# Optimization experiments

Measured on AMD Instinct MI355X. Metric: run time of the kernel, lower is better.

Reference implementation:

```python
import jax, jax.numpy as jnp
from jax import lax

D_MODEL = 1024
BATCH = 2
SEQ = 8192
DEPTH = 2
DEC_BATCH = 32
DEC_SEQ = 4
PAST_LEN = 8192
PAGE_SIZE = 128

N_A_LAYERS = DEPTH // 2
N_B_LAYERS = DEPTH - N_A_LAYERS
GDN_HEADS = 8
GDN_DK = 128
GDN_DV = 128
GDN_QK_DIM = GDN_HEADS * GDN_DK
GDN_V_DIM = GDN_HEADS * GDN_DV
GDN_CONV_DIM = 2 * GDN_QK_DIM + GDN_V_DIM
GDN_PROJ = GDN_CONV_DIM + GDN_V_DIM + 2 * GDN_HEADS
CONV_W = 4
GDN_CHUNK = 64
NSA_HEADS = 16
NSA_KV_HEADS = 4
NSA_HPG = NSA_HEADS // NSA_KV_HEADS
NSA_DH = D_MODEL // NSA_HEADS
CMP_BLOCK = 32
CMP_STRIDE = 16
CMP_HIDDEN = NSA_DH
SEL_BLOCK = 64
N_SEL = 16
WINDOW = 512
Q_BLOCK = 128
NSA_QG = NSA_HEADS * NSA_DH + 3 * NSA_HEADS
NSA_KV_PROJ = 6 * NSA_KV_HEADS * NSA_DH
PEER_HEADS = 8
PEER_DQ = 256
PEER_HALF = PEER_DQ // 2
N_KEYS = 128
N_EXPERTS = N_KEYS * N_KEYS
PEER_TOPK = 16
PEER_TOKEN_BLOCK = 128
EPS = 1e-6
NEG = -1e30
BIG = 1e30


def rmsnorm(x, gain):
    xf = x.astype(jnp.float32)
    y = xf * lax.rsqrt(jnp.mean(xf * xf, axis=-1, keepdims=True) + EPS)
    return (y * gain.astype(jnp.float32)).astype(x.dtype)


def l2norm(x):
    xf = x.astype(jnp.float32)
    return xf * lax.rsqrt(jnp.sum(xf * xf, axis=-1, keepdims=True) + EPS)


def masked_softmax(s, mask):
    s = jnp.where(mask, s, NEG)
    m = jnp.max(s, axis=-1, keepdims=True)
    p = jnp.exp(s - m) * mask
    return p / jnp.maximum(jnp.sum(p, axis=-1, keepdims=True), 1e-30)


def alibi_slopes():
    h = jnp.arange(1, NSA_HEADS + 1, dtype=jnp.float32)
    return jnp.exp2(-8.0 * h / NSA_HEADS).reshape(NSA_KV_HEADS, NSA_HPG)


def short_conv(u, buf0, w):
    L = u.shape[1]
    buf = jnp.concatenate([buf0.astype(u.dtype), u], axis=1)
    y = sum(buf[:, i:i + L] * w[i] for i in range(CONV_W))
    return jax.nn.silu(y), buf[:, L:]


def gated_delta_rule(q, k, v, g, beta, s0):
    Bsz, L, H, DK = q.shape
    C = GDN_CHUNK if L % GDN_CHUNK == 0 else L
    n = L // C

    def chunks(t):
        t = t.reshape((Bsz, n, C, H) + t.shape[3:])
        return jnp.moveaxis(t, (1, 3), (0, 2))

    qc, kc, vc, gc, bc = chunks(q), chunks(k), chunks(v), chunks(g), chunks(beta)
    gcum = jnp.cumsum(gc, axis=-1)
    idx = jnp.arange(C)
    lower = idx[:, None] >= idx[None, :]
    strict = idx[:, None] > idx[None, :]
    diff = gcum[..., :, None] - gcum[..., None, :]
    decay = jnp.where(lower, jnp.exp(jnp.where(lower, diff, 0.0)), 0.0)
    kb = kc * bc[..., None]
    a_mat = jnp.where(strict, jnp.einsum('nbhik,nbhjk->nbhij', kb, kc) * decay, 0.0)
    eye = jnp.eye(C, dtype=jnp.float32)
    t_mat = lax.linalg.triangular_solve(eye + a_mat, jnp.broadcast_to(eye, a_mat.shape),
                                        left_side=True, lower=True, unit_diagonal=True)
    u = t_mat @ (vc * bc[..., None])
    w = t_mat @ (kb * jnp.exp(gcum)[..., None])
    qk = jnp.where(lower, jnp.einsum('nbhik,nbhjk->nbhij', qc, kc) * decay, 0.0)

    def step(S, xs):
        q_i, k_i, u_i, w_i, g_i, qk_i = xs
        v_new = u_i - w_i @ S
        o = (q_i * jnp.exp(g_i)[..., None]) @ S + qk_i @ v_new
        g_last = g_i[..., -1]
        k_dec = k_i * jnp.exp(g_last[..., None] - g_i)[..., None]
        S = S * jnp.exp(g_last)[..., None, None] + jnp.einsum('bhck,bhcv->bhkv', k_dec, v_new)
        return S, o

    S, o = lax.scan(step, s0, (qc, kc, u, w, gcum, qk))
    o = jnp.moveaxis(o, (0, 2), (1, 3)).reshape(Bsz, L, H, v.shape[-1])
    return o, S


def gdn_mixer(h, s0, conv0, w_in, conv_w, a_log, dt_bias, o_gain, w_out):
    B, L, _ = h.shape
    proj = h @ w_in
    qkv, conv_state = short_conv(proj[..., :GDN_CONV_DIM], conv0, conv_w)
    z = proj[..., GDN_CONV_DIM:GDN_CONV_DIM + GDN_V_DIM].reshape(B, L, GDN_HEADS, GDN_DV)
    a = proj[..., GDN_CONV_DIM + GDN_V_DIM:GDN_CONV_DIM + GDN_V_DIM + GDN_HEADS].astype(jnp.float32)
    b = proj[..., GDN_CONV_DIM + GDN_V_DIM + GDN_HEADS:].astype(jnp.float32)
    q = l2norm(qkv[..., :GDN_QK_DIM].reshape(B, L, GDN_HEADS, GDN_DK)) * (GDN_DK ** -0.5)
    k = l2norm(qkv[..., GDN_QK_DIM:2 * GDN_QK_DIM].reshape(B, L, GDN_HEADS, GDN_DK))
    v = qkv[..., 2 * GDN_QK_DIM:].reshape(B, L, GDN_HEADS, GDN_DV).astype(jnp.float32)
    g = -jnp.exp(a_log.astype(jnp.float32)) * jax.nn.softplus(a + dt_bias.astype(jnp.float32))
    beta = jax.nn.sigmoid(b)
    o, s_new = gated_delta_rule(q, k, v, g, beta, s0.astype(jnp.float32))
    o = rmsnorm(o, o_gain) * jax.nn.silu(z.astype(jnp.float32))
    return o.reshape(B, L, GDN_V_DIM).astype(h.dtype) @ w_out, s_new, conv_state


def peer(h, w_q, sub_keys, u, v):
    shape = h.shape
    flat = h.reshape(-1, D_MODEL)
    n = flat.shape[0]
    blk = PEER_TOKEN_BLOCK
    nb = -(-n // blk)
    flat = jnp.pad(flat, ((0, nb * blk - n), (0, 0))).reshape(nb, blk, D_MODEL)

    def block(hb):
        q = (hb @ w_q).reshape(blk, PEER_HEADS, 2, PEER_HALF)
        s = jnp.einsum('thpd,hpkd->thpk', q, sub_keys, preferred_element_type=jnp.float32)
        s1, i1 = lax.top_k(s[:, :, 0], PEER_TOPK)
        s2, i2 = lax.top_k(s[:, :, 1], PEER_TOPK)
        cand = (s1[..., :, None] + s2[..., None, :]).reshape(blk, PEER_HEADS, PEER_TOPK * PEER_TOPK)
        cidx = (i1[..., :, None] * N_KEYS + i2[..., None, :]).reshape(blk, PEER_HEADS, PEER_TOPK * PEER_TOPK)
        top_s, pos = lax.top_k(cand, PEER_TOPK)
        eidx = jnp.take_along_axis(cidx, pos, axis=-1)
        gate = jax.nn.softmax(top_s, axis=-1)
        ue = u[eidx]
        ve = v[eidx]
        act = jax.nn.gelu(jnp.einsum('td,thkd->thk', hb, ue, preferred_element_type=jnp.float32))
        return jnp.einsum('thk,thkd->td', (gate * act).astype(ve.dtype), ve,
                          preferred_element_type=jnp.float32)

    out = lax.map(block, flat).reshape(nb * blk, D_MODEL)[:n]
    return out.reshape(shape).astype(h.dtype)


def shared_kv_rows(x, kv_ln, kv_w, k_gain):
    B, L, _ = x.shape
    kv = (rmsnorm(x, kv_ln) @ kv_w).reshape(B, L, 6, NSA_KV_HEADS, NSA_DH)
    k_sel = rmsnorm(kv[:, :, 2], k_gain[1])
    k_win = rmsnorm(kv[:, :, 4], k_gain[2])
    rows = jnp.stack([kv[:, :, 0], kv[:, :, 1], k_sel, kv[:, :, 3]], axis=2)
    win = jnp.stack([k_win, kv[:, :, 5]], axis=2)
    return rows, win


def compress(seq, w1, pe, w2):
    B, T, G, Dh = seq.shape
    n_chunk = T // CMP_STRIDE
    c = seq[:, :n_chunk * CMP_STRIDE].reshape(B, n_chunk, CMP_STRIDE, G, Dh)
    first = jnp.einsum('bcrgd,rdh->bcgh', c, w1[:CMP_STRIDE])
    second = jnp.einsum('bcrgd,rdh->bcgh', c, w1[CMP_STRIDE:])
    pe_term = jnp.einsum('rd,rdh->h', pe, w1)
    hid = jax.nn.gelu(first[:, :-1] + second[:, 1:] + pe_term)
    return jnp.einsum('bcgh,hd->bcgd', hid, w2)


def nsa_context(rows, win_all, win_pos0, q_block, band_len, k_gain, phi_w1, phi_pe, phi_w2):
    B, T = rows.shape[:2]
    k_cmp = rmsnorm(compress(rows[:, :, 0], phi_w1[0], phi_pe[0], phi_w2[0]), k_gain[0])
    v_cmp = compress(rows[:, :, 1], phi_w1[1], phi_pe[1], phi_w2[1])
    n_cmp = k_cmp.shape[1]
    cmp_start = jnp.arange(n_cmp, dtype=jnp.int32) * CMP_STRIDE
    cmp_end = cmp_start + CMP_BLOCK - 1
    n_sel = -(-T // SEL_BLOCK)
    sel = jnp.pad(rows[:, :, 2:], ((0, 0), (0, n_sel * SEL_BLOCK - T), (0, 0), (0, 0), (0, 0)))
    sel = sel.reshape(B, n_sel, SEL_BLOCK, 2, NSA_KV_HEADS, NSA_DH).transpose(3, 0, 4, 1, 2, 5)
    sel_start = jnp.arange(n_sel, dtype=jnp.int32) * SEL_BLOCK
    overlap = ((cmp_start[:, None] < sel_start[None, :] + SEL_BLOCK)
               & (cmp_end[:, None] >= sel_start[None, :])).astype(jnp.float32)
    return (k_cmp, v_cmp, cmp_end, sel[0], sel[1], overlap,
            win_all[:, :, 0], win_all[:, :, 1], win_pos0, q_block, band_len)


def nsa_mixer(h, pos0, ctx, w_qg, q_gain, w_out):
    k_cmp, v_cmp, cmp_end, k_sel, v_sel, overlap, k_win, v_win, win_pos0, q_block, band_len = ctx
    B, L, _ = h.shape
    G, HPG, DH = NSA_KV_HEADS, NSA_HPG, NSA_DH
    nb = L // q_block
    proj = h @ w_qg
    q = rmsnorm(proj[..., :NSA_HEADS * DH].reshape(B, L, G, HPG, DH), q_gain)
    gates = jax.nn.sigmoid(proj[..., NSA_HEADS * DH:].astype(jnp.float32)).reshape(B, L, 3, G, HPG)
    q_b = q.reshape(B, nb, q_block, G, HPG, DH).swapaxes(0, 1)
    g_b = gates.reshape(B, nb, q_block, 3, G, HPG).swapaxes(0, 1)
    t_b = (pos0 + jnp.arange(L, dtype=jnp.int32)).reshape(nb, q_block)
    starts = jnp.arange(nb, dtype=jnp.int32) * q_block
    slopes = alibi_slopes()[None, None, :, :, None]
    n_sel = k_sel.shape[2]
    k_top = min(N_SEL, n_sel)
    blk_ids = jnp.arange(n_sel, dtype=jnp.int32)
    bi = jnp.arange(B)[:, None, None, None]
    gi = jnp.arange(G)[None, None, :, None]
    scale = NSA_DH ** -0.5

    def block(args):
        qq, gg, tt, st = args
        dist_c = (tt[:, None] - cmp_end[None, :]).astype(jnp.float32)
        s_c = jnp.einsum('bqgnd,bcgd->bqgnc', qq, k_cmp, preferred_element_type=jnp.float32) * scale
        s_c = s_c - slopes * dist_c[None, :, None, None, :]
        p_c = masked_softmax(s_c, (dist_c >= 0)[None, :, None, None, :])
        o_c = jnp.einsum('bqgnc,bcgd->bqgnd', p_c.astype(v_cmp.dtype), v_cmp,
                         preferred_element_type=jnp.float32)
        imp = jnp.einsum('bqgnc,cj->bqgj', p_c, overlap)
        cur = tt // SEL_BLOCK
        forced = ((blk_ids[None] == 0) | (blk_ids[None] == cur[:, None])
# ... rest of the reference not shown
```

## Files before the change

kernel.hip:

```cpp
#include <hip/hip_runtime.h>
#include <cstdio>
#include <cstdint>

constexpr int DM = 1024, PB = 2, PT = 8192, SB = 32, SL = 4, PAST = 8192, PAGE = 128;
constexpr int MP = PB * PT;
constexpr int MS = SB * SL;
constexpr int MTOK = MP + MS;
constexpr int GH = 8, GDK = 128, GDV = 128, GCONV = 3072, GPROJ = 4112, CHUNK = 64, NCH = PT / CHUNK;
constexpr int NH = 16, NG = 4, HPG = 4, DH = 64, NQG = 1072, NKV = 1536, NKVQ = 2816, NKVQ_REAL = 2608;
constexpr int WINDOW = 512, NSELP = 128, NSELS = 129, NCMP = 511;
constexpr int PEH = 8, PEDQ = 256, PEHALF = 128, NKEYS = 128, NEXP = 16384, PETOP = 16;
constexpr int NPAGES = PAST / PAGE;
constexpr float EPS = 1e-6f;

constexpr size_t O_YP = 0;
constexpr size_t O_YS = O_YP + (size_t)MP * DM;
constexpr size_t O_KVP = O_YS + (size_t)MS * DM;
constexpr size_t O_WINP = O_KVP + (size_t)MP * 1024;
constexpr size_t O_GDNP = O_WINP + (size_t)PB * 512 * 512;
constexpr size_t O_CONVP = O_GDNP + (size_t)PB * GH * 128 * 128;
constexpr size_t O_KVS = O_CONVP + (size_t)PB * 3 * GCONV;
constexpr size_t O_WINS = O_KVS + (size_t)MS * 1024;
constexpr size_t O_GDNS = O_WINS + (size_t)SB * 512 * 512;
constexpr size_t O_CONVS = O_GDNS + (size_t)SB * GH * 128 * 128;
// ... 406 lines not shown
        return frsq((((s0.x + s0.y) + (s0.z + s0.w)) + ((s1.x + s1.y) + (s1.z + s1.w))) * (1.f / DM) + EPS); }
    __device__ __forceinline__ void e8(int row, int col, f32x4 a, f32x4 b) const {
        if (col < NKVQ_REAL) { const float rs = rstd(row); a = a * rs; b = b * rs; *(v4u*)(O + (size_t)row * NKVQ + col) = (v4u){pk2(a.x, a.y), pk2(a.z, a.w), pk2(b.x, b.y), pk2(b.z, b.w)}; }
    }
    __device__ __forceinline__ void e4(int row, int col, f32x4 a) const {
        if (col < NKVQ_REAL) { a = a * rstd(row); *(v2u*)(O + (size_t)row * NKVQ + col) = (v2u){pk2(a.x, a.y), pk2(a.z, a.w)}; }
    }
};

template <class Fn>
__device__ __forceinline__ void skinny_gemm(Frame& F, const bf16* A, const bf16* Bt, int N, int row_base, const Fn& fn) {
    const int fr = F.lane & 15, fq = F.lane >> 4;
    const int nun = N / 16;
    for (int u = F.bid; u < nun; u += F.G) {
        const bf16* ap = Bt + (size_t)(u * 16 + fr) * DM + fq * 8;
        const bf16* bp = A + (size_t)(F.wave * 16 + fr) * DM + fq * 8;
        f32x4 acc = {0.f, 0.f, 0.f, 0.f};
#pragma unroll 8
        for (int ks = 0; ks < 32; ++ks) acc = MFMA16(ld8(ap + ks * 32), ld8(bp + ks * 32), acc);
        fn.e4(row_base + F.wave * 16 + fr, u * 16 + 4 * fq, acc);
    }
}

template <class Fn>
__device__ __forceinline__ void gemm_all(Frame& F, const bf16* A, const bf16* Bt, int N, const Fn& fn) {
    pg8::Gemm g{A, Bt, MP, N, DM}; pg8::StaticOrder S; S.init(MP, N, F.G, F.bid);
    pg8::EpiFn<Fn> E{fn};
    pg8::gemm_phase<pg8::EpiFn<Fn>, pg8::StaticOrder, true, true>(F.lds, g, S, E);
    skinny_gemm(F, A + (size_t)MP * DM, Bt, N, MP, fn);
}

__device__ __forceinline__ void p0_transpose_item(const float* W, int N, bf16* WT, int row_off, const float* gain, LAS float* scr, int item, int lane) {
    const int nblk = (N + 31) / 32, kb = item / nblk, nb = item % nblk, k0 = 64 * kb, n0 = 32 * nb;
#pragma unroll 8
    for (int i = 0; i < 32; ++i) { const int kk = 2 * i + (lane >> 5); const int n = n0 + (lane & 31);
        float v = 0.f; if (n < N) { v = W[(size_t)(k0 + kk) * N + n]; if (gain) v *= gain[k0 + kk]; }
        scr[kk * 33 + (lane & 31)] = v; }
    LDS_WAIT(); asm volatile("" ::: "memory");
    const int c = lane & 7;
#pragma unroll
    for (int j = 0; j < 4; ++j) { const int n = (lane >> 3) + 8 * j; const LAS float* s = scr + (8 * c) * 33 + n;
        v4u o; o.x = pk2(s[0 * 33], s[1 * 33]); o.y = pk2(s[2 * 33], s[3 * 33]); o.z = pk2(s[4 * 33], s[5 * 33]); o.w = pk2(s[6 * 33], s[7 * 33]);
        if (n0 + n < N) *(v4u*)(WT + (size_t)(row_off + n0 + n) * DM + k0 + 8 * c) = o; }
    LDS_WAIT(); asm volatile("" ::: "memory");
}
__device__ __forceinline__ void rms_row_to_bf16(const float* xrow, bf16* orow, int lane) {
    const f32x4* xr = (const f32x4*)xrow + lane;
    f32x4 v[4]; float s = 0.f;
#pragma unroll
    for (int j = 0; j < 4; ++j) { v[j] = xr[64 * j]; s += (v[j].x * v[j].x + v[j].y * v[j].y) + (v[j].z * v[j].z + v[j].w * v[j].w); }
    const float rstd = frsq(wave_sum(s) * (1.f / DM) + EPS);
    v2u* o8 = (v2u*)orow + lane;
#pragma unroll
    for (int j = 0; j < 4; ++j) { v2u w; w.x = pk2(v[j].x * rstd, v[j].y * rstd); w.y = pk2(v[j].z * rstd, v[j].w * rstd); o8[64 * j] = w; }
}
__device__ __forceinline__ void rms_row_to_bf16_i8(const float* xrow, bf16* orow, unsigned* o8row, float* hs, int lane) {
    const f32x4* xr = (const f32x4*)xrow + lane;
    f32x4 v[4]; float s = 0.f, mx = 0.f;
#pragma unroll
    for (int j = 0; j < 4; ++j) { v[j] = xr[64 * j]; s += (v[j].x * v[j].x + v[j].y * v[j].y) + (v[j].z * v[j].z + v[j].w * v[j].w);
        mx = fmaxf(mx, fmaxf(fmaxf(fabsf(v[j].x), fabsf(v[j].y)), fmaxf(fabsf(v[j].z), fabsf(v[j].w)))); }
    const float rstd = frsq(wave_sum(s) * (1.f / DM) + EPS);
    mx = fmaxf(mx, dpp_f<DPP_XOR1>(mx)); mx = fmaxf(mx, dpp_f<DPP_XOR2>(mx)); mx = fmaxf(mx, dpp_f<DPP_HMIR>(mx)); mx = fmaxf(mx, dpp_f<DPP_MIR>(mx)); mx = x32_max(x16_max(mx));
    const float hmax = fmaxf(mx * rstd, 1e-20f), qs = 127.f * frcp(hmax);
    if (lane == 0) *hs = hmax * (1.f / 127.f);
    v2u* o16 = (v2u*)orow + lane;
#pragma unroll
    for (int j = 0; j < 4; ++j) { const f32x4 y = v[j] * rstd; v2u w; w.x = pk2(y.x, y.y); w.y = pk2(y.z, y.w); o16[64 * j] = w; o8row[lane + 64 * j] = pk_i8(y * qs); }
}
__device__ __forceinline__ const float* xin_row(Frame& F, int row) { return row < MP ? FIN(0) + (size_t)row * DM : FIN(1) + (size_t)(row - MP) * DM; }

__device__ __forceinline__ void peer_tables_to_fp8(Frame& F, size_t thr, size_t nthr, size_t lo = 0, size_t hi = (size_t)2 * NEXP * DM / 8) {
    const size_t gt = thr, NGT = nthr;
        for (int t = 0; t < 2; ++t) { const f32x4* src = (const f32x4*)FIN(27 + t); v2u* dst = (v2u*)WSP(unsigned char, t == 0 ? WS_PU : WS_PV); const float* pln = FIN(24);
            for (size_t i0 = lo + gt; i0 < hi; i0 += (size_t)4 * NGT) {
                f32x4 a[4], b[4];
#pragma unroll
                for (int u = 0; u < 4; ++u) { const size_t i = i0 + (size_t)u * NGT; if (i < hi) { a[u] = src[2 * i]; b[u] = src[2 * i + 1]; } }
#pragma unroll
                for (int u = 0; u < 4; ++u) { const size_t i = i0 + (size_t)u * NGT; if (i < hi) {
                    if (t == 0) { const float* gp = pln + ((i >> 21) << 10) + ((i & 127) << 3); a[u] = a[u] * *(const f32x4*)gp * 32.f; b[u] = b[u] * *(const f32x4*)(gp + 4) * 32.f; }
                    else { a[u] = a[u] * 16.f; b[u] = b[u] * 16.f; }
                    int w0, w1;
                    if (t == 0) { w0 = (int)pk_i8(a[u] * 19.f); w1 = (int)pk_i8(b[u] * 19.f); }
                    else { w0 = __builtin_amdgcn_cvt_pk_fp8_f32(a[u].x, a[u].y, 0, false); w0 = __builtin_amdgcn_cvt_pk_fp8_f32(a[u].z, a[u].w, w0, true);
                           w1 = __builtin_amdgcn_cvt_pk_fp8_f32(b[u].x, b[u].y, 0, false); w1 = __builtin_amdgcn_cvt_pk_fp8_f32(b[u].z, b[u].w, w1, true); }
                    dst[((((i >> 21) * 8 + ((i & 127) >> 4)) * (size_t)NEXP + ((i >> 7) & (NEXP - 1))) << 4) + (i & 15)] = (v2u){(unsigned)w0, (unsigned)w1}; } } } }
}

constexpr int FD_BUF = 16384;
__device__ __forceinline__ void fs_direct_task(Frame& F, int task) {
    int lane_ = F.lane; asm volatile("" : "+v"(lane_));
    const int lane = lane_, w = F.wave, fr = lane & 15, fq = lane >> 4, kv = w >> 2, g = w & 3, bs = task >> 4, c0 = (task & 15) * 32;
    LAS unsigned char* L = F.lds; asm volatile("" : "+v"(L));
    const float* cache = FIN(2); const int* pt = (const int*)FIN(6) + bs * NPAGES;
    const float* base[2];
#pragma unroll
    for (int nt = 0; nt < 2; ++nt) { const int t0 = 16 * (c0 + 16 * nt + fr); base[nt] = cache + ((size_t)pt[t0 >> 7] * PAGE + (t0 & 127)) * 1024 + kv * 256 + g * 64 + 8 * fq; }
    const bf16* wsrc[2]; int wdst[2];
#pragma unroll
    for (int q = 0; q < 2; ++q) { const int item = F.tid + 512 * q, kvw = item >> 9, n = (item >> 2) & 127, kq = item & 3;
// ... 14 lines not shown
        FD_WSTORE((buf) ^ 1); FD_WLOAD((ks) + 2); \
        __syncthreads(); } while (0)
#define FD_ROW(S, r) do { bf16x8 b0_[2], b1_[2]; _Pragma("unroll") for (int nt_ = 0; nt_ < 2; ++nt_) { b0_[nt_] = cvt8(S[nt_][0], S[nt_][1]); b1_[nt_] = cvt8(S[nt_][2], S[nt_][3]); } \
        FD_DATA(S, (r) + 2); \
        FD_KSTEP(b0_, 2 * (r), 0); FD_KSTEP(b1_, 2 * (r) + 1, 1); } while (0)
    FD_WLOAD(0); FD_WSTORE(0); FD_WLOAD(1); FD_DATA(S0, 0); FD_DATA(S1, 1);
    __syncthreads();
#pragma unroll 1
    for (int r = 0; r < 16; r += 2) { FD_ROW(S0, r); FD_ROW(S1, r + 1); }
#undef FD_KSTEP
#undef FD_ROW
#undef FD_DATA
#undef FD_WLOAD
#undef FD_WSTORE
    bf16* fs = WSP(bf16, WS_FS) + ((size_t)(bs * 4 + g) * 512 + c0 + fr) * 256 + kv * 128 + 4 * fq;
#pragma unroll
    for (int nt = 0; nt < 2; ++nt)
#pragma unroll
        for (int mt = 0; mt < 8; ++mt) *(v2u*)(fs + (size_t)nt * 16 * 256 + 16 * mt) = (v2u){pk2(acc[nt][mt][0], acc[nt][mt][1]), pk2(acc[nt][mt][2], acc[nt][mt][3])};
    __syncthreads();
}

__device__ __forceinline__ void p0_prologue(Frame& F) {
    LAS float* scr = (LAS float*)(F.lds + F.wave * 16384);
    const int gw = F.bid * 8 + F.wave, NGW = F.G * 8;
    const int gt = F.bid * 512 + F.tid, NGT = F.G * 512;
    {
        constexpr int I_IN = 128 * 16, I_OA = 32 * 16, I_KV = 48 * 16, I_QG = 34 * 16, I_OB = 32 * 16, I_PQ = 64 * 16;
        constexpr int NITEMS = I_IN + I_OA + I_KV + I_QG + I_OB + 2 * I_PQ;
        for (int it = gw; it < NITEMS; it += NGW) {
            int r = it;
            if (r < I_IN) {
                const int kb = r / 128, nb = r % 128, k0 = 64 * kb, n0 = 32 * nb; const float* W = FIN(8); const float* gain = FIN(7);
#pragma unroll 8
                for (int i = 0; i < 32; ++i) { const int kk = 2 * i + (F.lane >> 5); scr[kk * 33 + (F.lane & 31)] = W[(size_t)(k0 + kk) * GPROJ + n0 + (F.lane & 31)] * gain[k0 + kk]; }
                LDS_WAIT(); asm volatile("" ::: "memory");
                const int c = F.lane & 7;
#pragma unroll
                for (int j = 0; j < 4; ++j) { const int n = (F.lane >> 3) + 8 * j; const LAS float* s = scr + (8 * c) * 33 + n;
                    v4u o; o.x = pk2(s[0 * 33], s[1 * 33]); o.y = pk2(s[2 * 33], s[3 * 33]); o.z = pk2(s[4 * 33], s[5 * 33]); o.w = pk2(s[6 * 33], s[7 * 33]);
                    *(v4u*)(WSP(bf16, WS_WIN_T) + (size_t)(n0 + n) * DM + k0 + 8 * c) = o; }
                LDS_WAIT(); asm volatile("" ::: "memory");
                continue; }
            r -= I_IN;
            if (r < I_OA) { p0_transpose_item(FIN(13), 1024, WSP(bf16, WS_WOA_T), 0, nullptr, scr, r, F.lane); continue; } r -= I_OA;
            if (r < I_KV) { p0_transpose_item(FIN(15), NKV, WSP(bf16, WS_WKVQ_T), 0, FIN(14), scr, r, F.lane); continue; } r -= I_KV;
            if (r < I_QG) { p0_transpose_item(FIN(21), NQG, WSP(bf16, WS_WKVQ_T), NKV, FIN(20), scr, r, F.lane); continue; } r -= I_QG;
            if (r < I_OB) { p0_transpose_item(FIN(23), 1024, WSP(bf16, WS_WOB_T), 0, nullptr, scr, r, F.lane); continue; } r -= I_OB;
            if (r < I_PQ) { p0_transpose_item(FIN(25), 2048, WSP(bf16, WS_WPQ_T), 0, FIN(24), scr, r, F.lane); continue; } r -= I_PQ;
            p0_transpose_item(FIN(25) + (size_t)1024 * 2048, 2048, WSP(bf16, WS_WPQ_T) + (size_t)2048 * 1024, 0, FIN(24) + 1024, scr, r, F.lane);
        }
        for (int i = gt; i < (NKVQ - NKVQ_REAL) * DM / 8; i += NGT) ((v4u*)(WSP(bf16, WS_WKVQ_T) + (size_t)NKVQ_REAL * DM))[i] = (v4u){0u, 0u, 0u, 0u};
        for (int i = gt; i < 16 * 1024; i += NGT) { const int j = i >> 10, k = i & 1023; WSP(float, WS_WAB)[i] = FIN(7)[k] * FIN(8)[(size_t)k * GPROJ + 4096 + j]; }
    }
    for (int m = gw; m < MTOK; m += NGW) rms_row_to_bf16(xin_row(F, m), WSP(bf16, WS_XNA) + (size_t)m * DM, F.lane);
    {
        if (F.G != 256) peer_tables_to_fp8(F, (size_t)gt, (size_t)NGT);
        const f32x4* sk = (const f32x4*)FIN(26); v4u* dk = (v4u*)WSP(bf16, WS_SUBK);
        for (int i = gt; i < 2 * 8 * 2 * 128 * 128 / 8; i += NGT) { const f32x4 a = sk[2 * i], b = sk[2 * i + 1]; v4u w; w.x = pk2(a.x, a.y); w.y = pk2(a.z, a.w); w.z = pk2(b.x, b.y); w.w = pk2(b.z, b.w); dk[i] = w; }
    }
    for (int i = gt; i < 2 * 64 * 2048; i += NGT) { const int kv = i >> 17, hh = (i >> 11) & 63, k = i & 2047;
        WSP(bf16, WS_W1T)[i] = (bf16)f2bf(FIN(17)[((size_t)kv * 2048 + k) * 64 + hh]); }
    for (int i = gt; i < 2 * 4 * 2 * 64 * 8; i += NGT) { const int e = i & 7, ln = (i >> 3) & 63, sx = (i >> 9) & 1, dt = (i >> 10) & 3, kv = i >> 12, fr_ = ln & 15, fq_ = ln >> 4;
        WSP(bf16, WS_W2F)[i] = (bf16)f2bf(FIN(19)[((size_t)kv * 64 + 16 * (2 * sx + (e >> 2)) + 4 * fq_ + (e & 3)) * 64 + 16 * dt + fr_]); }
    for (int it = gw; it < 128; it += NGW) { const int kv = it >> 6, h = it & 63; float s = 0.f;
        for (int k = F.lane; k < 2048; k += 64) s += FIN(18)[(size_t)kv * 2048 + k] * FIN(17)[((size_t)kv * 2048 + k) * 64 + h];
        s = wave_sum(s); if (F.lane == 0) WSP(float, WS_PETERM)[it] = s; }
    {
        bf16* wbd = WSP(bf16, WS_W1BD);
        for (int i = gt; i < 256 * 2048; i += NGT) { const int n = i >> 11, col = i & 2047, kv = n >> 7, sec = (n >> 6) & 1, hh = n & 63;
            float v = 0.f; if ((col >> 10) == kv) { const int k = col & 1023, r = (k >> 6) + 16 * sec, d = k & 63; v = FIN(17)[(((size_t)kv * 32 + r) * 64 + d) * 64 + hh]; }
            wbd[i] = (bf16)f2bf(v); }
    }
    {
        const f32x4* src = (const f32x4*)FIN(3); f32x4* dst = (f32x4*)(F.out + O_WINS);
        const int per_b = 508 * 512 / 4;
        for (int i = gt; i < SB * per_b; i += NGT) { const int b = i / per_b, r = i % per_b; dst[(size_t)b * (512 * 512 / 4) + r] = src[(size_t)b * (512 * 512 / 4) + 4 * 512 / 4 + r]; }
    }
    for (int i = gt; i < SB * NG * 544 * 64; i += NGT) {
        const int d = i & 63, r = (i >> 6) % 544, bg = (i >> 6) / 544, g = bg & 3, b = bg >> 2;
        if (r < 512) { const float* cw = FIN(3) + (((size_t)b * 512 + r) * 2) * 256 + g * 64 + d;
            WSP(bf16, WS_SKWIN)[i] = (bf16)f2bf(cw[0]);
            WSP(bf16, WS_SVWINT)[((size_t)bg * 64 + d) * 544 + r] = (bf16)f2bf(cw[256]); }
        else if (r >= 516) { WSP(bf16, WS_SKWIN)[i] = 0; WSP(bf16, WS_SVWINT)[((size_t)bg * 64 + d) * 544 + r] = 0; }
    }
}

constexpr int P2_QS = 0, P2_KS = 17408, P2_KBGT = 34816, P2_VBT = 53248, P2_AM = 71680, P2_TB = 89088, P2_G = 98304, P2_TF = 99328, P2_XF = 116736;
// ... 647 lines not shown
          for (int j = 0; j < 8; ++j) p9_axpy16(A[j], cj[j], o); }
        P9_GATHER(A, nia);
        { const float cj[8] = {P9V_C(8), P9V_C(9), P9V_C(10), P9V_C(11), P9V_C(12), P9V_C(13), P9V_C(14), P9V_C(15)};
#pragma unroll
          for (int j = 0; j < 8; ++j) p9_axpy16(B[j], cj[j], o); }
#undef P9V_C
        const bool g0b = lane & 8;
        float q[8], r[4], sv[2];
#pragma unroll
        for (int i = 0; i < 8; ++i) { const float keep = g0b ? o[i].y : o[i].x, send = g0b ? o[i].x : o[i].y; q[i] = keep + dpp_f<DPP_ROR8>(send); }
#pragma unroll
        for (int i = 0; i < 4; ++i) r[i] = swapsum16(q[2 * i], q[2 * i + 1]);
#pragma unroll
        for (int i = 0; i < 2; ++i) sv[i] = swapsum32(r[2 * i], r[2 * i + 1]);
        const float y0 = x0 + sv[0], y1 = x1 + sv[1];
        if (mode == 0) {
            float* xs = xsb + (size_t)t * DM; xs[0] = y0; xs[8] = y1;
            bf16* xn = WSP(bf16, WS_XNA) + (size_t)t * DM + eoff; xn[0] = (bf16)f2bf(y0); xn[8] = (bf16)f2bf(y1);
            const float ss = wave_sum(y0 * y0 + y1 * y1);
            if (lane == 0) WSP(float, WS_SSQ)[(size_t)t * 8 + slice] = ss;
        } else {
            float* y = (t < MP ? F.out + O_YP + (size_t)t * DM : F.out + O_YS + (size_t)(t - MP) * DM) + eoff;
            y[0] = y0; y[8] = y1;
        }
        if (!more) break;
        t = tn; ia = nia; ib = nib; g0 = ng0; g1 = ng1; x0 = nx0; x1 = nx1;
#pragma unroll
        for (int x = 0; x < 8; ++x) pw[x] = npw[x];
    }
#undef P9V_META
}
#undef P9_GATHER

constexpr float QSCALE = 0.125f * 1.4426950408889634f;
constexpr int PP_VT = 0;
__device__ __forceinline__ float rms64(float v) { return frsq(wave_sum(v * v) * (1.f / 64.f) + EPS); }

__device__ __forceinline__ void pp_q_row(Frame& F, int row, const bf16* kvq, const float qg) {
    const int lane = F.lane;
    bf16* qn = WSP(bf16, WS_QN) + (size_t)row * 1024;
#pragma unroll 4
    for (int hd = 0; hd < 16; ++hd) { const float v = bf2f(kvq[NKV + hd * 64 + lane]); qn[hd * 64 + lane] = (bf16)f2bf(v * rms64(v) * qg); }
    if (lane < 48) WSP(float, WS_GATES)[(size_t)row * 48 + lane] = sigmoid_f(bf2f(kvq[NKV + 1024 + lane]));
}
__device__ __forceinline__ f32x4 rms64x4(f32x4 v) { const float ss = row_sum16((v.x * v.x + v.y * v.y) + (v.z * v.z + v.w * v.w)); return v * (frsq(ss * (1.f / 64.f) + EPS)); }
__device__ __forceinline__ v2u pk4(f32x4 v) { return (v2u){pk2(v.x, v.y), pk2(v.z, v.w)}; }
__device__ __forceinline__ void pp_prompt_tile(Frame& F, int unit) {
    const int lane = F.lane, w = F.wave, b = unit >> 7, t0 = (unit & 127) * 64, g = lane >> 4, d4 = (lane & 15) * 4;
    LAS unsigned char* L = F.lds; asm volatile("" : "+v"(L));
    LAS bf16* vt = (LAS bf16*)(L + PP_VT);
    const f32x4 kg1 = *(const f32x4*)(FIN(16) + 64 + d4), kg2 = *(const f32x4*)(FIN(16) + 128 + d4), qg = *(const f32x4*)(FIN(22) + d4) * QSCALE;
    v2u nv[6], nq[4], ngl;
#define PP_FETCH(rr_) do { const int row_ = b * PT + t0 + 8 * w + ((rr_) < 8 ? (rr_) : 7); const v2u* kvq_ = (const v2u*)(WSP(bf16, WS_KVQ) + (size_t)row_ * NKVQ) + lane;        \
        _Pragma("unroll") for (int sidx_ = 0; sidx_ < 6; ++sidx_) nv[sidx_] = kvq_[64 * sidx_]; \
        _Pragma("unroll") for (int i_ = 0; i_ < 4; ++i_) nq[i_] = kvq_[64 * (6 + i_)]; \
        ngl = ((const v2u*)(WSP(bf16, WS_KVQ) + (size_t)row_ * NKVQ))[640 + (lane & 15)]; } while (0)
    PP_FETCH(0);
#pragma unroll 1
    for (int rr = 0; rr < 8; ++rr) {
        const int tl = 8 * w + rr, t = t0 + tl, row = b * PT + t;
        f32x4 v[6], q[4]; const f32x4 gl = {bflo(ngl.x), bfhi(ngl.x), bflo(ngl.y), bfhi(ngl.y)};
#pragma unroll
        for (int sidx = 0; sidx < 6; ++sidx) v[sidx] = (f32x4){bflo(nv[sidx].x), bfhi(nv[sidx].x), bflo(nv[sidx].y), bfhi(nv[sidx].y)};
#pragma unroll
        for (int i = 0; i < 4; ++i) q[i] = (f32x4){bflo(nq[i].x), bfhi(nq[i].x), bflo(nq[i].y), bfhi(nq[i].y)};
        PP_FETCH(rr + 1);
// ... 758 lines not shown
#ifndef PH_MASK
#define PH_MASK 0xFFFFFFFFu
#endif
#define IN(k) (((PH_MASK >> (k)) & 1u) && lo <= (k) && (k) < hi)
#define SEAM(k) do { if (IN(k) && IN((k) + 1)) xcd_barrier(bar); } while (0)
    const int gw = F.bid * 8 + F.wave, NGW = F.G * 8;

#ifndef REPX
#define REPX 0
#endif
#ifndef REPY
#define REPY 0
#endif
#ifndef REP_MASK
#define REP_MASK 0u
#endif
#define PHASE(k, ...) if (IN(k)) { _Pragma("unroll 1") for (int rep_ = 0; rep_ < (int)((REP_MASK >> (k)) & 1u) + 1; ++rep_) { if (rep_) xcd_barrier(bar); __VA_ARGS__ } } SEAM(k);
    PHASE(0, p0_prologue(F);)
    if (IN(1) && F.G != 256) { for (int task = F.bid; task < 512; task += F.G) fs_direct_task(F, task); }
    if (IN(1) && IN(2) && F.G != 256) xcd_barrier(bar);
    PHASE(2, gemm_all(F, WSP(bf16, WS_XNA), WSP(bf16, WS_WIN_T), 4096, FnBf16{WSP(bf16, WS_PROJ), 4096});)
    PHASE(3, for (int u = F.bid; u < 2048 + 256; u += F.G) { if (u < 2048) p2_chunk(F, u); else p2_sample(F, u - 2048); })
    PHASE(4, if (F.G == 256) { const int x = F.bid & 7, idx = F.bid >> 3;
                 if (idx < 8) p3_scan(F, x * 2 + (idx >> 2), idx & 3);
                 else { const int j = (idx - 8) * 8 + x;
                        const size_t n8 = (size_t)2 * NEXP * DM / 8; const int p0 = j < 128 ? 6 * j : 768 + 13 * (j - 128), p1 = p0 + (j < 128 ? 6 : 13);
                        peer_tables_to_fp8(F, (size_t)F.tid, (size_t)512, n8 * p0 / 1600, n8 * p1 / 1600);
                        __syncthreads();
                        for (int task = j; task < 512; task += 192) fs_direct_task(F, task); } }
             else { for (int u = F.bid; u < 64; u += F.G) p3_scan(F, u >> 2, u & 3); })
    PHASE(5, p4_rows(F, gw, NGW);
             for (int id = gw; id < 8192; id += NGW) compress_sample(F, id);)
    PHASE(6, gemm_all(F, WSP(bf16, WS_OG), WSP(bf16, WS_WOA_T), 1024, FnResid{WSP(float, WS_XS), FIN(0), FIN(1)});)
    PHASE(7, for (int r = gw; r < MTOK; r += NGW) rms_row_to_bf16_i8(WSP(float, WS_XS) + (size_t)r * DM, WSP(bf16, WS_XNB) + (size_t)r * DM, WSP(unsigned, WS_XN8) + (size_t)r * (DM / 4), WSP(float, WS_HS) + r, F.lane);)
    PHASE(8, gemm_all(F, WSP(bf16, WS_XNB), WSP(bf16, WS_WPQ_T), 2048, FnBf16{WSP(bf16, WS_QPEER), 2048});)
    PHASE(9, p8_phase(F, 0);)
    int pg_slice = F.bid & 7, pg_first = (F.bid >> 3) * 8 + F.wave, pg_stride = ((F.G - (F.bid & 7) + 7) >> 3) * 8;
#define PEER_GROUPS() do { if (MISC[8 + 3] != 0u && (F.G & 7) == 0) { const unsigned c_ = xb_ld(&barw[XB_XCNT(F.lane & 15)]); const bool ok_ = (F.lane & 15) < 8 ? c_ == (unsigned)(F.G >> 3) : c_ == 0u; \
        if (__builtin_amdgcn_ballot_w64(ok_) == ~0ull && bar.x < 8u) { pg_slice = (int)bar.x; pg_first = (int)MISC[8 + 2] * 8 + F.wave; pg_stride = F.G; } } } while (0)
    PHASE(10, PEER_GROUPS(); p9u_wave(F, 0, pg_slice, pg_first, pg_stride);)
    PHASE(11, PEER_GROUPS(); p9v_wave(F, 0, pg_slice, pg_first, pg_stride, 0);)
    PHASE(12, gemm_all(F, WSP(bf16, WS_XNA), WSP(bf16, WS_WKVQ_T), NKVQ, FnKvq{WSP(bf16, WS_KVQ), WSP(float, WS_SSQ)});)
    PHASE(13, for (int u = F.bid; u < 256; u += F.G) pp_prompt_tile(F, u);
              if (F.G == 256) { compress_prompt_split(F, F.bid * 2 + (F.wave >> 2)); if (F.bid < MS) pp_sample_row(F, F.bid, F.wave); }
              else { for (int r = gw; r < MS; r += NGW) pp_sample_row(F, r); for (int id = gw; id < 512; id += NGW) compress_prompt(F, id); })
    PHASE(14, if (F.G == 256) {
                  _Pragma("unroll 1") for (int q_ = 0; q_ < 1 + REPX; ++q_) { if (F.bid < 128) nsa_sample_wg(F, F.bid); }
                  __syncthreads();
                  { const int i_ = F.bid >> 3;
                    if (i_ < 16) { nsa_wg(F, F.bid & 7, i_); nsa_wg(F, F.bid & 7, 31 - i_); } else { nsa_wg(F, F.bid & 7, 16 + i_); nsa_wg(F, F.bid & 7, 79 - i_); } }
              } else { for (int id = gw; id < 128 + 4096; id += NGW) { if (id < 128) nsa_unit<true>(F, id); else nsa_unit<false>(F, id - 128); } })
    PHASE(15, gemm_all(F, WSP(bf16, WS_OG), WSP(bf16, WS_WOB_T), 1024, FnResid{WSP(float, WS_XS), WSP(float, WS_XS), WSP(float, WS_XS) + (size_t)MP * DM});)
    PHASE(16, for (int r = gw; r < MTOK; r += NGW) rms_row_to_bf16_i8(WSP(float, WS_XS) + (size_t)r * DM, WSP(bf16, WS_XNB) + (size_t)r * DM, WSP(unsigned, WS_XN8) + (size_t)r * (DM / 4), WSP(float, WS_HS) + r, F.lane);)
    PHASE(17, gemm_all(F, WSP(bf16, WS_XNB), WSP(bf16, WS_WPQ_T) + (size_t)2048 * 1024, 2048, FnBf16{WSP(bf16, WS_QPEER), 2048});)
    PHASE(18, p8_phase(F, 1);)
    PHASE(19, PEER_GROUPS(); p9u_wave(F, 1, pg_slice, pg_first, pg_stride);)
    PHASE(20, PEER_GROUPS(); p9v_wave(F, 1, pg_slice, pg_first, pg_stride, 1);)
#undef IN
#undef SEAM
}

extern "C" void kernel_launch(void* const* d_in, const int* in_sizes, int n_in, void* d_out, int out_size, void* d_ws, size_t ws_size, hipStream_t stream) {
    static int grid = 0;
    if (grid == 0) {
        if (n_in != 29 || (size_t)out_size != O_END || ws_size < WS_END) { fprintf(stderr, "kernel_launch: unexpected shapes n_in %d out %d ws %zu (need %zu)\n", n_in, out_size, ws_size, (size_t)WS_END); grid = -1; return; }
        int dev = 0, cus = 0, per_cu = 0;
        if (hipGetDevice(&dev) != hipSuccess || hipDeviceGetAttribute(&cus, hipDeviceAttributeMultiprocessorCount, dev) != hipSuccess) { grid = -1; return; }
        if (hipFuncSetAttribute((const void*)mk_fwd, hipFuncAttributeMaxDynamicSharedMemorySize, LDS_BYTES) != hipSuccess) { fprintf(stderr, "kernel_launch: hipFuncSetAttribute failed\n"); grid = -1; return; }
        if (hipOccupancyMaxActiveBlocksPerMultiprocessor(&per_cu, (const void*)mk_fwd, 512, LDS_BYTES) != hipSuccess || per_cu < 1) fprintf(stderr, "kernel_launch: occupancy query reports %d\n", per_cu);
        (void)hipGetLastError();
        grid = cus;
    }
    if (grid < 0) return;
    if (hipMemsetAsync((char*)d_ws + WS_CTL, 0, CTL_BYTES, stream) != hipSuccess) return;
    Args a{};
    for (int i = 0; i < 29; ++i) a.in[i] = (const float*)d_in[i];
    a.out = (float*)d_out; a.ws = (unsigned char*)d_ws;
#if MK_SINGLE
    a.ph_lo = 0; a.ph_hi = NPHASE;
    hipLaunchKernelGGL(mk_fwd, dim3(grid), dim3(512), LDS_BYTES, stream, a);
#else
    for (int p = 0; p < NPHASE; ++p) { a.ph_lo = p; a.ph_hi = p + 1; hipLaunchKernelGGL(mk_fwd, dim3(grid), dim3(512), LDS_BYTES, stream, a); }
#endif
    const hipError_t le = hipPeekAtLastError();
    if (le != hipSuccess) fprintf(stderr, "kernel_launch: launch failed: %s\n", hipGetErrorName(le));
}
```

Baseline: 2.451 ms.

## Pipeline PEER value retrieval with async LDS DMA and batch row loads

```diff
diff --git a/kernel.hip b/kernel.hip
--- a/kernel.hip
+++ b/kernel.hip
@@ -462,10 +462,15 @@
 
 __device__ __forceinline__ void p0_transpose_item(const float* W, int N, bf16* WT, int row_off, const float* gain, LAS float* scr, int item, int lane) {
     const int nblk = (N + 31) / 32, kb = item / nblk, nb = item % nblk, k0 = 64 * kb, n0 = 32 * nb;
-#pragma unroll 8
-    for (int i = 0; i < 32; ++i) { const int kk = 2 * i + (lane >> 5); const int n = n0 + (lane & 31);
-        float v = 0.f; if (n < N) { v = W[(size_t)(k0 + kk) * N + n]; if (gain) v *= gain[k0 + kk]; }
-        scr[kk * 33 + (lane & 31)] = v; }
+    { const int n = n0 + (lane & 31); const bool inb = n < N; const float* wp = W + (size_t)(k0 + (lane >> 5)) * N + (inb ? n : N - 1);
+      float v[32];
+#pragma unroll
+      for (int i = 0; i < 32; ++i) v[i] = wp[(size_t)(2 * i) * N];
+      if (gain) { const float* gp = gain + k0 + (lane >> 5);
+#pragma unroll
+          for (int i = 0; i < 32; ++i) v[i] *= gp[2 * i]; }
+#pragma unroll
+      for (int i = 0; i < 32; ++i) scr[(2 * i + (lane >> 5)) * 33 + (lane & 31)] = inb ? v[i] : 0.f; }
     LDS_WAIT(); asm volatile("" ::: "memory");
     const int c = lane & 7;
 #pragma unroll
@@ -479,6 +484,15 @@
     f32x4 v[4]; float s = 0.f;
 #pragma unroll
     for (int j = 0; j < 4; ++j) { v[j] = xr[64 * j]; s += (v[j].x * v[j].x + v[j].y * v[j].y) + (v[j].z * v[j].z + v[j].w * v[j].w); }
+    const float rstd = frsq(wave_sum(s) * (1.f / DM) + EPS);
+    v2u* o8 = (v2u*)orow + lane;
+#pragma unroll
+    for (int j = 0; j < 4; ++j) { v2u w; w.x = pk2(v[j].x * rstd, v[j].y * rstd); w.y = pk2(v[j].z * rstd, v[j].w * rstd); o8[64 * j] = w; }
+}
+__device__ __forceinline__ void rms_fin_bf16(const f32x4 v0, const f32x4 v1, const f32x4 v2, const f32x4 v3, bf16* orow, int lane) {
+    const f32x4 v[4] = {v0, v1, v2, v3}; float s = 0.f;
+#pragma unroll
+    for (int j = 0; j < 4; ++j) s += (v[j].x * v[j].x + v[j].y * v[j].y) + (v[j].z * v[j].z + v[j].w * v[j].w);
     const float rstd = frsq(wave_sum(s) * (1.f / DM) + EPS);
     v2u* o8 = (v2u*)orow + lane;
 #pragma unroll
@@ -497,6 +511,38 @@
     v2u* o16 = (v2u*)orow + lane;
 #pragma unroll
     for (int j = 0; j < 4; ++j) { const f32x4 y = v[j] * rstd; v2u w; w.x = pk2(y.x, y.y); w.y = pk2(y.z, y.w); o16[64 * j] = w; o8row[lane + 64 * j] = pk_i8(y * qs); }
+}
+__device__ __forceinline__ void rms_fin_bf16_i8(const f32x4 v0, const f32x4 v1, const f32x4 v2, const f32x4 v3, bf16* orow, unsigned* o8row, float* hs, int lane) {
+    const f32x4 v[4] = {v0, v1, v2, v3}; float s = 0.f, mx = 0.f;
+#pragma unroll
+    for (int j = 0; j < 4; ++j) { s += (v[j].x * v[j].x + v[j].y * v[j].y) + (v[j].z * v[j].z + v[j].w * v[j].w);
+        mx = fmaxf(mx, fmaxf(fmaxf(fabsf(v[j].x), fabsf(v[j].y)), fmaxf(fabsf(v[j].z), fabsf(v[j].w)))); }
+    const float rstd = frsq(wave_sum(s) * (1.f / DM) + EPS);
+    mx = fmaxf(mx, dpp_f<DPP_XOR1>(mx)); mx = fmaxf(mx, dpp_f<DPP_XOR2>(mx)); mx = fmaxf(mx, dpp_f<DPP_HMIR>(mx)); mx = fmaxf(mx, dpp_f<DPP_MIR>(mx)); mx = x32_max(x16_max(mx));
+    const float hmax = fmaxf(mx * rstd, 1e-20f), qs = 127.f * frcp(hmax);
+    if (lane == 0) *hs = hmax * (1.f / 127.f);
+    v2u* o16 = (v2u*)orow + lane;
+#pragma unroll
+    for (int j = 0; j < 4; ++j) { const f32x4 y = v[j] * rstd; v2u w; w.x = pk2(y.x, y.y); w.y = pk2(y.z, y.w); o16[64 * j] = w; o8row[lane + 64 * j] = pk_i8(y * qs); }
+}
+__device__ __forceinline__ void rms_rows_phase(Frame& F, int gw, int ngw) {
+    int r = gw;
+    for (; r + 3 * ngw < MTOK; r += 4 * ngw) {
+        const f32x4* xa = (const f32x4*)(WSP(float, WS_XS) + (size_t)r * DM) + F.lane; const f32x4* xb = xa + (size_t)ngw * (DM / 4); const f32x4* xc = xb + (size_t)ngw * (DM / 4); const f32x4* xd = xc + (size_t)ngw * (DM / 4);
+        const f32x4 a0 = xa[0], a1 = xa[64], a2 = xa[128], a3 = xa[192], b0 = xb[0], b1 = xb[64], b2 = xb[128], b3 = xb[192];
+        const f32x4 c0 = xc[0], c1 = xc[64], c2 = xc[128], c3 = xc[192], d0 = xd[0], d1 = xd[64], d2 = xd[128], d3 = xd[192];
+        rms_fin_bf16_i8(a0, a1, a2, a3, WSP(bf16, WS_XNB) + (size_t)r * DM, WSP(unsigned, WS_XN8) + (size_t)r * (DM / 4), WSP(float, WS_HS) + r, F.lane);
+        rms_fin_bf16_i8(b0, b1, b2, b3, WSP(bf16, WS_XNB) + (size_t)(r + ngw) * DM, WSP(unsigned, WS_XN8) + (size_t)(r + ngw) * (DM / 4), WSP(float, WS_HS) + r + ngw, F.lane);
+        rms_fin_bf16_i8(c0, c1, c2, c3, WSP(bf16, WS_XNB) + (size_t)(r + 2 * ngw) * DM, WSP(unsigned, WS_XN8) + (size_t)(r + 2 * ngw) * (DM / 4), WSP(float, WS_HS) + r + 2 * ngw, F.lane);
+        rms_fin_bf16_i8(d0, d1, d2, d3, WSP(bf16, WS_XNB) + (size_t)(r + 3 * ngw) * DM, WSP(unsigned, WS_XN8) + (size_t)(r + 3 * ngw) * (DM / 4), WSP(float, WS_HS) + r + 3 * ngw, F.lane);
+    }
+    for (; r + ngw < MTOK; r += 2 * ngw) {
+        const f32x4* xa = (const f32x4*)(WSP(float, WS_XS) + (size_t)r * DM) + F.lane; const f32x4* xb = (const f32x4*)(WSP(float, WS_XS) + (size_t)(r + ngw) * DM) + F.lane;
+        const f32x4 a0 = xa[0], a1 = xa[64], a2 = xa[128], a3 = xa[192], b0 = xb[0], b1 = xb[64], b2 = xb[128], b3 = xb[192];
+        rms_fin_bf16_i8(a0, a1, a2, a3, WSP(bf16, WS_XNB) + (size_t)r * DM, WSP(unsigned, WS_XN8) + (size_t)r * (DM / 4), WSP(float, WS_HS) + r, F.lane);
+        rms_fin_bf16_i8(b0, b1, b2, b3, WSP(bf16, WS_XNB) + (size_t)(r + ngw) * DM, WSP(unsigned, WS_XN8) + (size_t)(r + ngw) * (DM / 4), WSP(float, WS_HS) + r + ngw, F.lane);
+    }
+    if (r < MTOK) rms_row_to_bf16_i8(WSP(float, WS_XS) + (size_t)r * DM, WSP(bf16, WS_XNB) + (size_t)r * DM, WSP(unsigned, WS_XN8) + (size_t)r * (DM / 4), WSP(float, WS_HS) + r, F.lane);
 }
 __device__ __forceinline__ const float* xin_row(Frame& F, int row) { return row < MP ? FIN(0) + (size_t)row * DM : FIN(1) + (size_t)(row - MP) * DM; }
 
@@ -577,8 +623,13 @@
             int r = it;
             if (r < I_IN) {
                 const int kb = r / 128, nb = r % 128, k0 = 64 * kb, n0 = 32 * nb; const float* W = FIN(8); const float* gain = FIN(7);
-#pragma unroll 8
-                for (int i = 0; i < 32; ++i) { const int kk = 2 * i + (F.lane >> 5); scr[kk * 33 + (F.lane & 31)] = W[(size_t)(k0 + kk) * GPROJ + n0 + (F.lane & 31)] * gain[k0 + kk]; }
+                { const float* wp = W + (size_t)(k0 + (F.lane >> 5)) * GPROJ + n0 + (F.lane & 31); const float* gp = gain + k0 + (F.lane >> 5); float v[32];
+#pragma unroll
+                  for (int i = 0; i < 32; ++i) v[i] = wp[(size_t)(2 * i) * GPROJ];
+#pragma unroll
+                  for (int i = 0; i < 32; ++i) v[i] *= gp[2 * i];
+#pragma unroll
+                  for (int i = 0; i < 32; ++i) scr[(2 * i + (F.lane >> 5)) * 33 + (F.lane & 31)] = v[i]; }
                 LDS_WAIT(); asm volatile("" ::: "memory");
                 const int c = F.lane & 7;
 #pragma unroll
@@ -598,7 +649,14 @@
         for (int i = gt; i < (NKVQ - NKVQ_REAL) * DM / 8; i += NGT) ((v4u*)(WSP(bf16, WS_WKVQ_T) + (size_t)NKVQ_REAL * DM))[i] = (v4u){0u, 0u, 0u, 0u};
         for (int i = gt; i < 16 * 1024; i += NGT) { const int j = i >> 10, k = i & 1023; WSP(float, WS_WAB)[i] = FIN(7)[k] * FIN(8)[(size_t)k * GPROJ + 4096 + j]; }
     }
-    for (int m = gw; m < MTOK; m += NGW) rms_row_to_bf16(xin_row(F, m), WSP(bf16, WS_XNA) + (size_t)m * DM, F.lane);
+    { int m = gw;
+      for (; m + 3 * NGW < MTOK; m += 4 * NGW) {
+          const f32x4* xa = (const f32x4*)xin_row(F, m) + F.lane; const f32x4* xb = (const f32x4*)xin_row(F, m + NGW) + F.lane; const f32x4* xc = (const f32x4*)xin_row(F, m + 2 * NGW) + F.lane; const f32x4* xd = (const f32x4*)xin_row(F, m + 3 * NGW) + F.lane;
+          const f32x4 a0 = xa[0], a1 = xa[64], a2 = xa[128], a3 = xa[192], b0 = xb[0], b1 = xb[64], b2 = xb[128], b3 = xb[192];
+          const f32x4 c0 = xc[0], c1 = xc[64], c2 = xc[128], c3 = xc[192], d0 = xd[0], d1 = xd[64], d2 = xd[128], d3 = xd[192];
+          rms_fin_bf16(a0, a1, a2, a3, WSP(bf16, WS_XNA) + (size_t)m * DM, F.lane); rms_fin_bf16(b0, b1, b2, b3, WSP(bf16, WS_XNA) + (size_t)(m + NGW) * DM, F.lane);
+          rms_fin_bf16(c0, c1, c2, c3, WSP(bf16, WS_XNA) + (size_t)(m + 2 * NGW) * DM, F.lane); rms_fin_bf16(d0, d1, d2, d3, WSP(bf16, WS_XNA) + (size_t)(m + 3 * NGW) * DM, F.lane); }
+      for (; m < MTOK; m += NGW) rms_row_to_bf16(xin_row(F, m), WSP(bf16, WS_XNA) + (size_t)m * DM, F.lane); }
     {
         if (F.G != 256) peer_tables_to_fp8(F, (size_t)gt, (size_t)NGT);
         const f32x4* sk = (const f32x4*)FIN(26); v4u* dk = (v4u*)WSP(bf16, WS_SUBK);
@@ -1312,6 +1370,84 @@
 }
 #undef P9_GATHER
 
+__device__ __forceinline__ void glds16_asm(const void* g, unsigned lds_base) {
+    unsigned sv; asm volatile("s_mov_b32 %0, m0\n\ts_mov_b32 m0, %2\n\ts_nop 0\n\tglobal_load_lds_dwordx4 %1, off\n\ts_mov_b32 m0, %0" : "=&s"(sv) : "v"(g), "s"(lds_base) : "memory"); }
+constexpr int PV_TILE = 16384, PV_CB = 8 * PV_TILE;
+typedef short s16x4 __attribute__((ext_vector_type(4)));
+struct P9M { v4u ia, ib; unsigned pw[8]; float g0, g1; f32x2 x; };
+#define P9V2_ALD(dst, ptr, off) asm volatile("global_load_dword %0, %1, off offset:" #off : "=v"(dst) : "v"(ptr) : "memory")
+#define P9V2_LAUNDER(M) "+v"(M.ia), "+v"(M.ib), "+v"(M.pw[0]), "+v"(M.pw[1]), "+v"(M.pw[2]), "+v"(M.pw[3]), "+v"(M.pw[4]), "+v"(M.pw[5]), "+v"(M.pw[6]), "+v"(M.pw[7]), "+v"(M.g0), "+v"(M.g1), "+v"(M.x)
+__device__ __forceinline__ void p9v2_wave(Frame& F, int layer, int slice, int first, int stride, int mode) {
+    int lane_ = F.lane; asm volatile("" : "+v"(lane_));
+    const int lane = lane_, gi = lane >> 3, sub = lane & 7, j0 = 8 * (sub >> 2) + (sub & 3), fr = lane & 15, fq = lane >> 4;
+    const unsigned char* tab = WSP(unsigned char, WS_PV) + (size_t)(layer * 8 + slice) * PE_SLICE_BYTES;
+    const unsigned sub16 = (unsigned)sub * 16u;
+    LAS unsigned char* Tu = F.lds + F.wave * PV_TILE;
+    LAS unsigned char* Tl = Tu + (4 * fq + (fr >> 2)) * 128 + 8 * (fr & 3);
+    LAS unsigned char* Cb = F.lds + PV_CB + F.wave * 128;
+    const unsigned char* ibase = (const unsigned char*)(WSP(unsigned short, WS_PEI) + gi * 16);
+    const unsigned* pab = WSP(unsigned, WS_PA) + lane;
+    const float* pegb = WSP(float, WS_PEG) + gi * 16 + j0;
+    const int eoff = slice * 128 + 32 * fq + 2 * fr;
+    float* xsb = WSP(float, WS_XS) + eoff;
+    int t = first; if (t >= MTOK) return;
+    P9M C, N1, N2;
+#define P9V2_META(M, tt) do { const unsigned char* ip_ = ibase + (size_t)(tt) * 256; const unsigned* pp_ = pab + (size_t)(tt) * 512; const float* gp_ = pegb + (size_t)(tt) * 128; const float* xp_ = xsb + (size_t)(tt) * DM; \
+        asm volatile("global_load_dwordx4 %0, %1, off" : "=v"(M.ia) : "v"(ip_) : "memory"); asm volatile("global_load_dwordx4 %0, %1, off offset:16" : "=v"(M.ib) : "v"(ip_) : "memory"); \
+        P9V2_ALD(M.pw[0], pp_, 0); P9V2_ALD(M.pw[1], pp_, 256); P9V2_ALD(M.pw[2], pp_, 512); P9V2_ALD(M.pw[3], pp_, 768); P9V2_ALD(M.pw[4], pp_, 1024); P9V2_ALD(M.pw[5], pp_, 1280); P9V2_ALD(M.pw[6], pp_, 1536); P9V2_ALD(M.pw[7], pp_, 1792); \
+        P9V2_ALD(M.g0, gp_, 0); P9V2_ALD(M.g1, gp_, 16); asm volatile("global_load_dwordx2 %0, %1, off" : "=v"(M.x) : "v"(xp_) : "memory"); } while (0)
+#define P9V2_DMA2(ks, M) do { const unsigned w_ = (ks) < 4 ? M.ia[(ks) & 3] : M.ib[(ks) & 3]; \
+        glds16_asm(tab + (((w_ & 0xffffu) << 7) + sub16), tu + (unsigned)((2 * (ks)) * 1024)); glds16_asm(tab + (((w_ >> 16) << 7) + sub16), tu + (unsigned)((2 * (ks) + 1) * 1024)); } while (0)
+#define P9V2_MM(ks) do { const unsigned cw_ = *(const LAS unsigned*)(Cb + 16 * (ks) + 4 * fq); \
+        const long ae_ = __builtin_bit_cast(long, (v2u){__builtin_amdgcn_perm(0u, cw_, 0x0c010c00u), __builtin_amdgcn_perm(0u, cw_, 0x0c030c02u)}); \
+        const long ao_ = __builtin_bit_cast(long, (v2u){__builtin_amdgcn_perm(0u, cw_, 0x010c000cu), __builtin_amdgcn_perm(0u, cw_, 0x030c020cu)}); \
+        _Pragma("unroll") for (int nt_ = 0; nt_ < 4; ++nt_) { const long b_ = __builtin_bit_cast(long, __builtin_amdgcn_ds_read_tr16_b64_v4i16((LAS s16x4*)(Tl + (ks) * 2048 + nt_ * 32))); \
+            acc_e[nt_] = __builtin_amdgcn_mfma_f32_16x16x32_fp8_fp8(ae_, b_, acc_e[nt_], 0, 0, 0); acc_o[nt_] = __builtin_amdgcn_mfma_f32_16x16x32_fp8_fp8(ao_, b_, acc_o[nt_], 0, 0, 0); } } while (0)
+#define P9V2_STEP(ks, NXT) do { asm volatile("s_waitcnt vmcnt(27)" ::: "memory"); P9V2_MM(ks); asm volatile("s_waitcnt lgkmcnt(0)" ::: "memory"); P9V2_DMA2(ks, NXT); } while (0)
+    const unsigned tu = __builtin_amdgcn_readfirstlane((unsigned)(size_t)Tu);
+    bool more = false; int tn = 0;
+#define P9V2_UNIT(CUR, NXT, NN) do { \
+        tn = t + stride; more = tn < MTOK; const int t2_ = tn + stride < MTOK ? tn + stride : (more ? tn : t);        \
+        P9V2_META(NN, t2_);                   \
+        float alo_ = 0.f, ahi_ = 0.f; \
+        _Pragma("unroll") for (int x_ = 0; x_ < 8; ++x_) { alo_ += bflo(CUR.pw[x_]); ahi_ += bfhi(CUR.pw[x_]); } \
+        const float c0_ = gelu_tanh(alo_ * 0.03125f) * CUR.g0 * 0.0625f, c1_ = gelu_tanh(ahi_ * 0.03125f) * CUR.g1 * 0.0625f;        \
+        { const int pk_ = __builtin_amdgcn_cvt_pk_fp8_f32(c0_ * 256.f, c1_ * 256.f, 0, false); Cb[8 * j0 + gi] = (unsigned char)(pk_ & 255); Cb[8 * (j0 + 4) + gi] = (unsigned char)((pk_ >> 8) & 255); } \
+        f32x4 acc_e[4], acc_o[4]; \
+        _Pragma("unroll") for (int i_ = 0; i_ < 4; ++i_) { acc_e[i_] = (f32x4){0.f, 0.f, 0.f, 0.f}; acc_o[i_] = (f32x4){0.f, 0.f, 0.f, 0.f}; } \
+        asm volatile("s_waitcnt vmcnt(27)" : P9V2_LAUNDER(NXT) :: "memory");        \
+        P9V2_MM(0); asm volatile("s_waitcnt lgkmcnt(0)" ::: "memory"); P9V2_DMA2(0, NXT); \
+        P9V2_STEP(1, NXT); P9V2_STEP(2, NXT); P9V2_STEP(3, NXT); P9V2_STEP(4, NXT); P9V2_STEP(5, NXT); P9V2_STEP(6, NXT); P9V2_STEP(7, NXT); \
+        const f32x4 se_ = fq == 0 ? acc_e[0] : fq == 1 ? acc_e[1] : fq == 2 ? acc_e[2] : acc_e[3], so_ = fq == 0 ? acc_o[0] : fq == 1 ? acc_o[1] : fq == 2 ? acc_o[2] : acc_o[3]; \
+        const float y0_ = CUR.x.x + se_[0] * (1.f / 256.f), y1_ = CUR.x.y + so_[0] * (1.f / 256.f); \
+        if (mode == 0) { \
+            *(f32x2*)(xsb + (size_t)t * DM) = (f32x2){y0_, y1_}; \
+            *(unsigned*)(WSP(bf16, WS_XNA) + (size_t)t * DM + eoff) = pk2(y0_, y1_); \
+            const float ss_ = wave_sum(y0_ * y0_ + y1_ * y1_); \
+            if (lane == 0) WSP(float, WS_SSQ)[(size_t)t * 8 + slice] = ss_; \
+        } else { \
+            float* y_ = (t < MP ? F.out + O_YP + (size_t)t * DM : F.out + O_YS + (size_t)(t - MP) * DM) + eoff; \
+            *(f32x2*)y_ = (f32x2){y0_, y1_}; \
+        } \
+    } while (0)
+    P9V2_META(C, t);
+    { const int t1 = t + stride < MTOK ? t + stride : t; P9V2_META(N1, t1); }
+    asm volatile("s_waitcnt vmcnt(13)" : P9V2_LAUNDER(C) :: "memory");
+    P9V2_DMA2(0, C); P9V2_DMA2(1, C); P9V2_DMA2(2, C); P9V2_DMA2(3, C); P9V2_DMA2(4, C); P9V2_DMA2(5, C); P9V2_DMA2(6, C); P9V2_DMA2(7, C);
+#pragma unroll 1
+    for (;;) {
+        P9V2_UNIT(C, N1, N2); if (!more) break; t = tn;
+        P9V2_UNIT(N1, N2, C); if (!more) break; t = tn;
+        P9V2_UNIT(N2, C, N1); if (!more) break; t = tn;
+    }
+    asm volatile("s_waitcnt vmcnt(0)" ::: "memory");
+#undef P9V2_UNIT
+#undef P9V2_STEP
+#undef P9V2_MM
+#undef P9V2_DMA2
+#undef P9V2_META
+}
+
 constexpr float QSCALE = 0.125f * 1.4426950408889634f;
 constexpr int PP_VT = 0;
 __device__ __forceinline__ float rms64(float v) { return frsq(wave_sum(v * v) * (1.f / 64.f) + EPS); }
@@ -2136,14 +2272,14 @@
     PHASE(5, p4_rows(F, gw, NGW);
              for (int id = gw; id < 8192; id += NGW) compress_sample(F, id);)
     PHASE(6, gemm_all(F, WSP(bf16, WS_OG), WSP(bf16, WS_WOA_T), 1024, FnResid{WSP(float, WS_XS), FIN(0), FIN(1)});)
-    PHASE(7, for (int r = gw; r < MTOK; r += NGW) rms_row_to_bf16_i8(WSP(float, WS_XS) + (size_t)r * DM, WSP(bf16, WS_XNB) + (size_t)r * DM, WSP(unsigned, WS_XN8) + (size_t)r * (DM / 4), WSP(float, WS_HS) + r, F.lane);)
+    PHASE(7, rms_rows_phase(F, gw, NGW);)
     PHASE(8, gemm_all(F, WSP(bf16, WS_XNB), WSP(bf16, WS_WPQ_T), 2048, FnBf16{WSP(bf16, WS_QPEER), 2048});)
     PHASE(9, p8_phase(F, 0);)
     int pg_slice = F.bid & 7, pg_first = (F.bid >> 3) * 8 + F.wave, pg_stride = ((F.G - (F.bid & 7) + 7) >> 3) * 8;
 #define PEER_GROUPS() do { if (MISC[8 + 3] != 0u && (F.G & 7) == 0) { const unsigned c_ = xb_ld(&barw[XB_XCNT(F.lane & 15)]); const bool ok_ = (F.lane & 15) < 8 ? c_ == (unsigned)(F.G >> 3) : c_ == 0u; \
         if (__builtin_amdgcn_ballot_w64(ok_) == ~0ull && bar.x < 8u) { pg_slice = (int)bar.x; pg_first = (int)MISC[8 + 2] * 8 + F.wave; pg_stride = F.G; } } } while (0)
     PHASE(10, PEER_GROUPS(); p9u_wave(F, 0, pg_slice, pg_first, pg_stride);)
-    PHASE(11, PEER_GROUPS(); p9v_wave(F, 0, pg_slice, pg_first, pg_stride, 0);)
+    PHASE(11, PEER_GROUPS(); p9v2_wave(F, 0, pg_slice, pg_first, pg_stride, 0);)
     PHASE(12, gemm_all(F, WSP(bf16, WS_XNA), WSP(bf16, WS_WKVQ_T), NKVQ, FnKvq{WSP(bf16, WS_KVQ), WSP(float, WS_SSQ)});)
     PHASE(13, for (int u = F.bid; u < 256; u += F.G) pp_prompt_tile(F, u);
               if (F.G == 256) { compress_prompt_split(F, F.bid * 2 + (F.wave >> 2)); if (F.bid < MS) pp_sample_row(F, F.bid, F.wave); }
@@ -2155,11 +2291,11 @@
                     if (i_ < 16) { nsa_wg(F, F.bid & 7, i_); nsa_wg(F, F.bid & 7, 31 - i_); } else { nsa_wg(F, F.bid & 7, 16 + i_); nsa_wg(F, F.bid & 7, 79 - i_); } }
               } else { for (int id = gw; id < 128 + 4096; id += NGW) { if (id < 128) nsa_unit<true>(F, id); else nsa_unit<false>(F, id - 128); } })
     PHASE(15, gemm_all(F, WSP(bf16, WS_OG), WSP(bf16, WS_WOB_T), 1024, FnResid{WSP(float, WS_XS), WSP(float, WS_XS), WSP(float, WS_XS) + (size_t)MP * DM});)
-    PHASE(16, for (int r = gw; r < MTOK; r += NGW) rms_row_to_bf16_i8(WSP(float, WS_XS) + (size_t)r * DM, WSP(bf16, WS_XNB) + (size_t)r * DM, WSP(unsigned, WS_XN8) + (size_t)r * (DM / 4), WSP(float, WS_HS) + r, F.lane);)
+    PHASE(16, rms_rows_phase(F, gw, NGW);)
     PHASE(17, gemm_all(F, WSP(bf16, WS_XNB), WSP(bf16, WS_WPQ_T) + (size_t)2048 * 1024, 2048, FnBf16{WSP(bf16, WS_QPEER), 2048});)
     PHASE(18, p8_phase(F, 1);)
     PHASE(19, PEER_GROUPS(); p9u_wave(F, 1, pg_slice, pg_first, pg_stride);)
-    PHASE(20, PEER_GROUPS(); p9v_wave(F, 1, pg_slice, pg_first, pg_stride, 1);)
+    PHASE(20, PEER_GROUPS(); p9v2_wave(F, 1, pg_slice, pg_first, pg_stride, 1);)
 #undef IN
 #undef SEAM
 }
```

Measured after the change: 2.396 ms (median of 2 runs). 1.02x faster.
